# Kernel optimization log

Measured on AMD Instinct MI355X. Metric: run time of the kernel, lower is better.

The kernel has to match this reference:

```python
"""Two-layer interleaved hybrid bidirectional encoder trunk.

Layer 0: pre-RMSNorm -> multi-head latent attention (low-rank compressed q and kv,
decoupled rotary key shared across heads, non-causal) widened with a SiLU gate path
-> output projection -> residual add.
Layer 1: pre-RMSNorm -> order-2 Hyena operator (centred width-3 short conv on the
projections, two implicit long filters generated by a sine FFN over sinusoidal
position features times an exponential-decay window, each filter two-sided
(forward + backward lags) and applied by FFT with zero padding to 2L) widened
with a SiLU gate path -> output projection -> residual add.
Final RMSNorm.

Input  x: (BATCH, SEQ, D_MODEL) float32
Output  : (BATCH, SEQ, D_MODEL)
"""
import math
import jax, jax.numpy as jnp
from jax import lax

D_MODEL = 1024
BATCH = 32
SEQ = 2048
DEPTH = 2

N_MIXERS = 2
RMS_EPS = 1e-6

MLA_HEADS = 8
QK_NOPE_DIM = 128
QK_ROPE_DIM = 64
V_HEAD_DIM = 128
Q_LORA_RANK = 384
KV_LORA_RANK = 256
ROPE_THETA = 10000.0
Q_BLOCK = 128
MLA_WIDTH = MLA_HEADS * V_HEAD_DIM
MLA_QK_DIM = QK_NOPE_DIM + QK_ROPE_DIM
MLA_IN_WIDTH = Q_LORA_RANK + KV_LORA_RANK + QK_ROPE_DIM + MLA_WIDTH

HYENA_WIDTH = D_MODEL
HYENA_ORDER = 2
SHORT_CONV = 3
POS_EMB_DIM = 33
POS_BANDS = (POS_EMB_DIM - 1) // 2
FILTER_HIDDEN = 64
N_DIRS = 2
DECAY_TARGET = 1e-2
FAST_DECAY_PCT = 0.3
SLOW_DECAY_PCT = 1.5
MIN_DECAY = math.log(DECAY_TARGET) / SLOW_DECAY_PCT
MAX_DECAY = math.log(DECAY_TARGET) / FAST_DECAY_PCT
FILTER_OUT_GAIN = 0.05
HYENA_IN_WIDTH = (HYENA_ORDER + 1) * HYENA_WIDTH + HYENA_WIDTH


def rms_norm(x, g):
    xf = x.astype(jnp.float32)
    y = xf * lax.rsqrt(jnp.mean(xf * xf, axis=-1, keepdims=True) + RMS_EPS)
    return (y * g.astype(jnp.float32)).astype(x.dtype)


def rope_tables(L):
    inv = 1.0 / (ROPE_THETA ** (jnp.arange(0, QK_ROPE_DIM, 2, dtype=jnp.float32) / QK_ROPE_DIM))
    ang = jnp.arange(L, dtype=jnp.float32)[:, None] * inv[None, :]
    return jnp.cos(ang), jnp.sin(ang)


def apply_rope(x, cos, sin):
    xf = x.astype(jnp.float32)
    x1, x2 = xf[..., :QK_ROPE_DIM // 2], xf[..., QK_ROPE_DIM // 2:]
    out = jnp.concatenate([x1 * cos - x2 * sin, x1 * sin + x2 * cos], axis=-1)
    return out.astype(x.dtype)


def mla_mixer(h, w_in, q_norm, w_uq, kv_norm, w_ukv, w_out):
    B, L, _ = h.shape
    proj = h @ w_in
    s1 = Q_LORA_RANK
    s2 = s1 + KV_LORA_RANK
    s3 = s2 + QK_ROPE_DIM
    c_q, c_kv, k_pe, gate = proj[..., :s1], proj[..., s1:s2], proj[..., s2:s3], proj[..., s3:]
    q = (rms_norm(c_q, q_norm) @ w_uq).reshape(B, L, MLA_HEADS, MLA_QK_DIM)
    q_nope, q_pe = q[..., :QK_NOPE_DIM], q[..., QK_NOPE_DIM:]
    kv = (rms_norm(c_kv, kv_norm) @ w_ukv).reshape(B, L, MLA_HEADS, QK_NOPE_DIM + V_HEAD_DIM)
    k_nope, v = kv[..., :QK_NOPE_DIM], kv[..., QK_NOPE_DIM:]
    cos, sin = rope_tables(L)
    q_pe = apply_rope(q_pe, cos[:, None, :], sin[:, None, :])
    k_pe = apply_rope(k_pe, cos, sin)
    scale = MLA_QK_DIM ** -0.5
    n_blk = L // Q_BLOCK

    def to_blocks(t):
        return jnp.moveaxis(t.reshape(B, n_blk, Q_BLOCK, *t.shape[2:]), 1, 0)

    def attend(blk):
        qn, qp = blk
        s = (jnp.einsum('bqhd,bkhd->bhqk', qn, k_nope)
             + jnp.einsum('bqhr,bkr->bhqk', qp, k_pe))
        p = jax.nn.softmax(s.astype(jnp.float32) * scale, axis=-1).astype(v.dtype)
        return jnp.einsum('bhqk,bkhd->bqhd', p, v)

    o = lax.map(attend, (to_blocks(q_nope), to_blocks(q_pe)))
    o = jnp.moveaxis(o, 0, 1).reshape(B, L, MLA_WIDTH)
    return (o * jax.nn.silu(gate)) @ w_out


def hyena_filters(L, w1, b1, w2, b2, w3, b3, w4, freq):
    f32 = jnp.float32
    t = jnp.linspace(0.0, 1.0, L, dtype=f32)[:, None]
    w = 2.0 * math.pi * jnp.arange(L, dtype=f32) / L
    bands = jnp.linspace(1e-4, POS_BANDS - 1, POS_BANDS, dtype=f32)
    fw = w[:, None] * bands[None, :]
    z = jnp.concatenate([t, jnp.cos(fw), -jnp.sin(fw)], axis=-1)
    fr = freq.astype(f32)
    a = jnp.sin(fr * (z @ w1.astype(f32) + b1.astype(f32)))
    a = jnp.sin(fr * (a @ w2.astype(f32) + b2.astype(f32)))
    a = jnp.sin(fr * (a @ w3.astype(f32) + b3.astype(f32)))
    hf = (a @ w4.astype(f32)).reshape(L, HYENA_ORDER, N_DIRS, HYENA_WIDTH)
    deltas = jnp.abs(jnp.linspace(MIN_DECAY, MAX_DECAY, HYENA_WIDTH, dtype=f32))
    decay = jnp.exp(-t * deltas[None, :])
    return hf * decay[:, None, None, :]


def two_sided_kernel(h_fwd, h_bwd):
    return jnp.concatenate([h_fwd, jnp.zeros_like(h_fwd[:1]), h_bwd[:0:-1]], axis=0)


def bidir_long_conv(u, k, bias):
    L = u.shape[1]
    uf = u.astype(jnp.float32)
    spec = jnp.fft.rfft(uf, n=2 * L, axis=1) * jnp.fft.rfft(k, n=2 * L, axis=0)[None]
    y = jnp.fft.irfft(spec, n=2 * L, axis=1)[:, :L]
    return (y + uf * bias.astype(jnp.float32)).astype(u.dtype)


def hyena_mixer(h, w_in, conv_w, conv_b, filt_w1, filt_b1, filt_w2, filt_b2,
                filt_w3, filt_b3, filt_w4, filt_freq, filt_bias, w_out):
    B, L, _ = h.shape
    proj = h @ w_in
    u, gate = proj[..., :(HYENA_ORDER + 1) * HYENA_WIDTH], proj[..., (HYENA_ORDER + 1) * HYENA_WIDTH:]
    pad = SHORT_CONV // 2
    up = jnp.pad(u, ((0, 0), (pad, pad), (0, 0)))
    u = conv_b + sum(up[:, j:j + L] * conv_w[j] for j in range(SHORT_CONV))
    x1 = u[..., :HYENA_WIDTH]
    x2 = u[..., HYENA_WIDTH:2 * HYENA_WIDTH]
    v = u[..., 2 * HYENA_WIDTH:]
    filt = hyena_filters(L, filt_w1, filt_b1, filt_w2, filt_b2, filt_w3, filt_b3, filt_w4, filt_freq)
    z = v
    for n, g_n in enumerate((x1, x2)):
        k = two_sided_kernel(filt[:, n, 0], filt[:, n, 1])
        z = g_n * bidir_long_conv(z, k, filt_bias[n])
    return (z * jax.nn.silu(gate)) @ w_out


def setup_inputs(seed: int = 0) -> dict:
    key = jax.random.key(seed)
    ks = iter(jax.random.split(key, 32))
    f32 = jnp.float32

    def nrm(shape, scale):
        return jax.random.normal(next(ks), shape, f32) * scale

    def gain(n):
        return jnp.ones((n,), f32) + nrm((n,), 0.01)

    d = D_MODEL
    return {
        "x": nrm((BATCH, SEQ, d), 1.0),
        "l0_norm": gain(d),
        "l0_w_in": nrm((d, MLA_IN_WIDTH), d ** -0.5),
        "l0_q_norm": gain(Q_LORA_RANK),
        "l0_w_uq": nrm((Q_LORA_RANK, MLA_HEADS * MLA_QK_DIM), Q_LORA_RANK ** -0.5),
        "l0_kv_norm": gain(KV_LORA_RANK),
        "l0_w_ukv": nrm((KV_LORA_RANK, MLA_HEADS * (QK_NOPE_DIM + V_HEAD_DIM)), KV_LORA_RANK ** -0.5),
        "l0_w_out": nrm((MLA_WIDTH, d), MLA_WIDTH ** -0.5),
        "l1_norm": gain(d),
        "l1_w_in": nrm((d, HYENA_IN_WIDTH), d ** -0.5),
        "l1_conv_w": nrm((SHORT_CONV, (HYENA_ORDER + 1) * HYENA_WIDTH), SHORT_CONV ** -0.5),
        "l1_conv_b": nrm(((HYENA_ORDER + 1) * HYENA_WIDTH,), 0.02),
        "l1_filt_w1": nrm((POS_EMB_DIM, FILTER_HIDDEN), POS_EMB_DIM ** -0.5),
        "l1_filt_b1": nrm((FILTER_HIDDEN,), 0.1),
        "l1_filt_w2": nrm((FILTER_HIDDEN, FILTER_HIDDEN), FILTER_HIDDEN ** -0.5),
        "l1_filt_b2": nrm((FILTER_HIDDEN,), 0.1),
        "l1_filt_w3": nrm((FILTER_HIDDEN, FILTER_HIDDEN), FILTER_HIDDEN ** -0.5),
        "l1_filt_b3": nrm((FILTER_HIDDEN,), 0.1),
        "l1_filt_w4": nrm((FILTER_HIDDEN, HYENA_ORDER * N_DIRS * HYENA_WIDTH), FILTER_OUT_GAIN * FILTER_HIDDEN ** -0.5),
        "l1_filt_freq": jnp.ones((FILTER_HIDDEN,), f32) + nrm((FILTER_HIDDEN,), 0.1),
        "l1_filt_bias": nrm((HYENA_ORDER, HYENA_WIDTH), 0.2),
        "l1_w_out": nrm((HYENA_WIDTH, d), HYENA_WIDTH ** -0.5),
        "final_norm": gain(d),
    }


def reference(x, l0_norm, l0_w_in, l0_q_norm, l0_w_uq, l0_kv_norm, l0_w_ukv, l0_w_out,
              l1_norm, l1_w_in, l1_conv_w, l1_conv_b, l1_filt_w1, l1_filt_b1, l1_filt_w2,
              l1_filt_b2, l1_filt_w3, l1_filt_b3, l1_filt_w4, l1_filt_freq, l1_filt_bias,
              l1_w_out, final_norm):
    mixers = (mla_mixer, hyena_mixer)
    layers = (
        (l0_norm, (l0_w_in, l0_q_norm, l0_w_uq, l0_kv_norm, l0_w_ukv, l0_w_out)),
        (l1_norm, (l1_w_in, l1_conv_w, l1_conv_b, l1_filt_w1, l1_filt_b1, l1_filt_w2, l1_filt_b2,
                   l1_filt_w3, l1_filt_b3, l1_filt_w4, l1_filt_freq, l1_filt_bias, l1_w_out)),
    )
    h = x
    for i in range(DEPTH):
        g, params = layers[i]
        h = h + mixers[i % N_MIXERS](rms_norm(h, g), *params)
    return rms_norm(h, final_norm)
```

## Files before the change

kernel.hip:

```cpp
#include <hip/hip_runtime.h>
#include <hip/hip_cooperative_groups.h>
#include <cstdio>
#include <cstdint>
namespace cg = cooperative_groups;

#define LAS __attribute__((address_space(3)))
typedef unsigned short bf16_t;
typedef short bf16x8 __attribute__((ext_vector_type(8)));
typedef short s16x4 __attribute__((ext_vector_type(4)));
typedef float f32x4 __attribute__((ext_vector_type(4)));
typedef float f32x16 __attribute__((ext_vector_type(16)));
typedef unsigned u32x4 __attribute__((ext_vector_type(4)));
typedef unsigned u32x2 __attribute__((ext_vector_type(2)));

constexpr int DM = 1024, NB = 32, SEQ = 2048, NTOK = NB * SEQ;
constexpr int NHEAD = 8, QKD = 192, NOPE = 128, ROPE = 64, VD = 128, QR = 384, KVR = 256;
constexpr int N0P = 1792;
constexpr float RMS_EPS = 1e-6f;

constexpr size_t MiB = 1u << 20;
constexpr size_t WS_W0   = 0;
constexpr size_t WS_WUQ  = 4 * MiB;
constexpr size_t WS_WUKV = 6 * MiB;
constexpr size_t WS_WO0  = 7 * MiB;
// ... 276 lines not shown
#pragma unroll
  for (int r = 0; r < 16; ++r) p0[r] = fmaf(p0[r], Cq, mnC);
#pragma unroll
  for (int r = 0; r < 16; ++r) p1[r] = fmaf(p1[r], Cq, mnC);
#pragma unroll
  for (int r = 0; r < 16; ++r) p0[r] = __builtin_amdgcn_exp2f(p0[r]);
}
__device__ __forceinline__ void finishSM(f32x16& p0, f32x16& p1, float alpha, float& l_reg, bf16x8& pa0, bf16x8& pa1, bf16x8& pa2, bf16x8& pa3) {
#pragma unroll
  for (int r = 0; r < 16; ++r) p1[r] = __builtin_amdgcn_exp2f(p1[r]);
  float ps = 0;
#pragma unroll
  for (int r = 0; r < 16; ++r) ps += p0[r];
#pragma unroll
  for (int r = 0; r < 16; ++r) ps += p1[r];
  { auto rr = __builtin_amdgcn_permlane32_swap(__float_as_uint(ps), __float_as_uint(ps), false, false);
    ps = __uint_as_float(rr[0]) + __uint_as_float(rr[1]); }
  l_reg = l_reg * alpha + ps;
#define PK4(P, BASE, OUT) do { unsigned a0 = cvtpk(P[BASE + 0], P[BASE + 1]), a1 = cvtpk(P[BASE + 2], P[BASE + 3]);   \
    unsigned b0 = cvtpk(P[BASE + 4], P[BASE + 5]), b1 = cvtpk(P[BASE + 6], P[BASE + 7]);                              \
    auto r0 = __builtin_amdgcn_permlane32_swap(a0, b0, false, false); auto r1 = __builtin_amdgcn_permlane32_swap(a1, b1, false, false); \
    u32x4 w = {r0[0], r1[0], r0[1], r1[1]}; OUT = *reinterpret_cast<bf16x8*>(&w); } while (0)
  PK4(p0, 0, pa0); PK4(p0, 8, pa1); PK4(p1, 0, pa2); PK4(p1, 8, pa3);
#undef PK4
}
__device__ __forceinline__ void qkt(f32x16& p0, f32x16& p1, const char* Kb, const bf16x8* qr, int an, int tn, int ap, int tp) {
  p0 = f32x16{}; p1 = f32x16{};
#pragma unroll
  for (int d0 = 0; d0 < 8; ++d0) { const int o = an + (((2 * d0) ^ tn) << 4);
    bf16x8 b0 = *reinterpret_cast<const bf16x8*>(Kb + o);
    bf16x8 b1 = *reinterpret_cast<const bf16x8*>(Kb + o + 32 * 256);
    p0 = __builtin_amdgcn_mfma_f32_32x32x16_bf16(b0, qr[d0], p0, 0, 0, 0);
    p1 = __builtin_amdgcn_mfma_f32_32x32x16_bf16(b1, qr[d0], p1, 0, 0, 0); }
#pragma unroll
  for (int d0 = 0; d0 < 4; ++d0) { const int o = ap + (((2 * d0) ^ tp) << 4);
    bf16x8 b0 = *reinterpret_cast<const bf16x8*>(Kb + o);
    bf16x8 b1 = *reinterpret_cast<const bf16x8*>(Kb + o + 32 * 128);
    p0 = __builtin_amdgcn_mfma_f32_32x32x16_bf16(b0, qr[8 + d0], p0, 0, 0, 0);
    p1 = __builtin_amdgcn_mfma_f32_32x32x16_bf16(b1, qr[8 + d0], p1, 0, 0, 0); }
}
__device__ __forceinline__ int v_st(int k, int c) { const int kk = (k & ~0xC) | ((k & 4) << 1) | ((k & 8) >> 1); return ((kk >> 3) * 4 + (c >> 5)) * 512 + ((kk & 7) * 32 + (c & 31)) * 2; }
__device__ __forceinline__ int v_rd_base(int lane) { return ((lane & 3) << 3) | (((lane >> 2) & 3) << 6) | (((lane >> 4) & 1) << 5) | (((lane >> 5) & 1) << 8); }
constexpr int v_rd_off(int d0, int ks, int half) { return d0 * 512 + ks * 4096 + half * 2048; }
template <int OFF> __device__ __forceinline__ s16x4 tr_read(int vb) {
  s16x4 r; asm volatile("ds_read_b64_tr_b16 %0, %1 offset:%2" : "=&v"(r) : "v"(vb), "i"(OFF) : "memory"); return r;
}
template <int D0> __device__ __forceinline__ void pv_one(f32x16& od, int vb, bf16x8 pa0, bf16x8 pa1, bf16x8 pa2, bf16x8 pa3) {
  const s16x4 l0 = tr_read<v_rd_off(D0, 0, 0)>(vb), h0 = tr_read<v_rd_off(D0, 0, 1)>(vb), l1 = tr_read<v_rd_off(D0, 1, 0)>(vb), h1 = tr_read<v_rd_off(D0, 1, 1)>(vb);
  const s16x4 l2 = tr_read<v_rd_off(D0, 2, 0)>(vb), h2 = tr_read<v_rd_off(D0, 2, 1)>(vb), l3 = tr_read<v_rd_off(D0, 3, 0)>(vb), h3 = tr_read<v_rd_off(D0, 3, 1)>(vb);
  asm volatile("s_waitcnt lgkmcnt(0)" ::: "memory"); SBAR();
#define PK(L, H) (bf16x8){L[0], L[1], L[2], L[3], H[0], H[1], H[2], H[3]}
  od = __builtin_amdgcn_mfma_f32_32x32x16_bf16(pa0, PK(l0, h0), od, 0, 0, 0);
  od = __builtin_amdgcn_mfma_f32_32x32x16_bf16(pa1, PK(l1, h1), od, 0, 0, 0);
  od = __builtin_amdgcn_mfma_f32_32x32x16_bf16(pa2, PK(l2, h2), od, 0, 0, 0);
  od = __builtin_amdgcn_mfma_f32_32x32x16_bf16(pa3, PK(l3, h3), od, 0, 0, 0);
#undef PK
}
__device__ __forceinline__ void pv_d0(f32x16* o, int vb, bf16x8 pa0, bf16x8 pa1, bf16x8 pa2, bf16x8 pa3) {
  pv_one<0>(o[0], vb, pa0, pa1, pa2, pa3); pv_one<1>(o[1], vb, pa0, pa1, pa2, pa3); pv_one<2>(o[2], vb, pa0, pa1, pa2, pa3); pv_one<3>(o[3], vb, pa0, pa1, pa2, pa3);
}

__device__ __forceinline__ int v_src(int p, int l) { const int sub = 2 * p + (l >> 5), wq = l & 31, kk = (sub >> 2) * 8 + (wq >> 2), c = (sub & 3) * 32 + (wq & 3) * 8, k = (kk & ~0xC) | ((kk & 4) << 1) | ((kk & 8) >> 1); return k * 2048 + 128 + c; }
__device__ __forceinline__ void attn_unit(const bf16_t* __restrict__ Qb, const bf16_t* __restrict__ KVh, const bf16_t* __restrict__ KPb,
                                          const bf16_t* __restrict__ SGb, bf16_t* __restrict__ OGb, const float* __restrict__ ssqq, char* lds, LAS unsigned char* ldsl) {
  constexpr int LDQ = 1536, LDK = 2048, seq = SEQ;
  int tid_o = threadIdx.x; asm volatile("" : "+v"(tid_o));
  const int tid = tid_o, wid = __builtin_amdgcn_readfirstlane(tid >> 6), lane = tid & 63, r32 = lane & 31, hi = lane >> 5;
  float* ws = (float*)(lds + LDS_WS) + wid * 64; float* li_l = ws; float* al_l = ws + 32;
  float m_reg = -1e30f, l_reg = 0; f32x16 o[4] = {}; bf16x8 qr[12];
  const float rq = __builtin_amdgcn_rsqf(ssqq[wid * QBLK + r32] * (1.f / 384.f) + RMS_EPS);
  const bf16_t* Qw = Qb + (long)(wid * QBLK + r32) * LDQ + hi * 8;
#pragma unroll
  for (int d0 = 0; d0 < 12; ++d0) qr[d0] = *reinterpret_cast<const bf16x8*>(Qw + d0 * 16);
  int on0, on1, opp, ov0, ov1;
  { const int r0 = 8 * wid + (lane >> 4), r1 = r0 + 4, c16 = lane & 15;
    on0 = r0 * LDK + ((c16 ^ (r0 & 7)) << 3); on1 = r1 * LDK + ((c16 ^ (r1 & 7)) << 3);
    const int rp = 8 * wid + (lane >> 3), c8 = lane & 7; opp = rp * 64 + ((c8 ^ ((rp >> 1) & 7)) << 3);
    ov0 = v_src(2 * wid, lane); ov1 = v_src(2 * wid + 1, lane);
  }
  const int an = r32 * 256, tn = hi ^ (r32 & 7), ap = BUF_KP + r32 * 128, tp = hi ^ ((r32 >> 1) & 7);
  const int vrd = BUF_V + v_rd_base(lane);
  const int ldsb = (int)(uintptr_t)lds;
#define DMA1(gp_, off_) __builtin_amdgcn_global_load_lds((const unsigned*)(gp_), (LAS unsigned*)(ldsl + (off_)), 16, 0, 0)
#define DMA_TILE(k0, bo) do { const bf16_t* kb_ = KVh + (size_t)(k0) * LDK; const bf16_t* pb_ = KPb + (size_t)(k0) * 64; const int bw_ = (bo); \
    DMA1(kb_ + on0, bw_ + BUF_KN + wid * 2048); DMA1(kb_ + on1, bw_ + BUF_KN + wid * 2048 + 1024); DMA1(pb_ + opp, bw_ + BUF_KP + wid * 1024); \
    DMA1(kb_ + ov0, bw_ + BUF_V + wid * 2048); DMA1(kb_ + ov1, bw_ + BUF_V + wid * 2048 + 1024); } while (0)
#define WAITBAR(N) do { asm volatile("s_waitcnt vmcnt(" #N ")\n\ts_barrier" ::: "memory"); SBAR(); } while (0)
#define RESC(a) do { if (__any((a) < 1.f)) { if (hi == 0) al_l[r32] = (a); asm volatile("s_waitcnt lgkmcnt(0)" ::: "memory"); \
    _Pragma("unroll") for (int d = 0; d < 4; ++d) _Pragma("unroll") for (int r = 0; r < 16; ++r) o[d][r] *= al_l[crow(r, hi)]; } } while (0)
  f32x16 pA0, pA1, pB0, pB1; float mnA, mnB, alA, alB; bf16x8 pa0, pa1, pa2, pa3; constexpr int NT = seq / KVBLK;
  int bprv = 0, bcur = BUF_BYTES, bnxt = 2 * BUF_BYTES;
  DMA_TILE(0, 0); DMA_TILE(KVBLK, BUF_BYTES);
  WAITBAR(5);
  qkt(pA0, pA1, lds, qr, an, tn, ap, tp); partialSM(pA0, pA1, m_reg, mnA, alA, rq);
  WAITBAR(0);
  DMA_TILE(2 * KVBLK, 2 * BUF_BYTES);
#define STEP(P0_, P1_, mnP, alP, Q0_, Q1_, alQ, t_) do { \
    SBAR(); qkt(P0_, P1_, lds + bcur, qr, an, tn, ap, tp); \
    finishSM(Q0_, Q1_, alQ, l_reg, pa0, pa1, pa2, pa3); SBAR(); \
    pv_d0(o, ldsb + bprv + vrd, pa0, pa1, pa2, pa3); partialSM(P0_, P1_, m_reg, mnP, alP, rq); \
    RESC(alP); \
    WAITBAR(0);                                                      \
    if ((t_) + 2 < NT) DMA_TILE(((t_) + 2) * KVBLK, bprv); \
    { const int x_ = bprv; bprv = bcur; bcur = bnxt; bnxt = x_; } } while (0)
  for (int j = 1; j + 1 < NT; j += 2) {
    STEP(pB0, pB1, mnB, alB, pA0, pA1, alA, j);
    STEP(pA0, pA1, mnA, alA, pB0, pB1, alB, j + 1);
  }
  SBAR(); qkt(pB0, pB1, lds + bcur, qr, an, tn, ap, tp);
  finishSM(pA0, pA1, alA, l_reg, pa0, pa1, pa2, pa3); SBAR();
  pv_d0(o, ldsb + bprv + vrd, pa0, pa1, pa2, pa3); partialSM(pB0, pB1, m_reg, mnB, alB, rq);
  RESC(alB);
  finishSM(pB0, pB1, alB, l_reg, pa0, pa1, pa2, pa3); SBAR();
  pv_d0(o, ldsb + bcur + vrd, pa0, pa1, pa2, pa3);
  if (hi == 0) li_l[r32] = l_reg; asm volatile("s_waitcnt lgkmcnt(0)" ::: "memory");
  __syncthreads();
  int tid2 = tid; asm volatile("" : "+v"(tid2));
  const int wid2 = tid2 >> 6, lane2 = tid2 & 63;
  char* ost = lds + wid2 * 8704;
#pragma unroll
  for (int r = 0; r < 16; ++r) { const int orow = crow(r, hi); const float rl = __builtin_amdgcn_rcpf(li_l[orow]);
#pragma unroll
    for (int d0 = 0; d0 < 4; ++d0) *(bf16_t*)(ost + orow * 272 + (d0 * 32 + r32) * 2) = f2bf(o[d0][r] * rl); }
  asm volatile("s_waitcnt lgkmcnt(0)" ::: "memory");
  const int wrow = wid2 * QBLK;
#pragma unroll 2
  for (int k = 0; k < 8; ++k) { const int p = lane2 + 64 * k, row = p >> 4, pc = p & 15; const int idx = (wrow + row) * 1024 + pc * 8;
    const u32x4 ov = *(const u32x4*)(ost + row * 272 + pc * 16); const u32x4 sg = *(const u32x4*)(SGb + idx);
    u32x4 w; w.x = cvtpk(bflo(ov.x) * bflo(sg.x), bfhi(ov.x) * bfhi(sg.x)); w.y = cvtpk(bflo(ov.y) * bflo(sg.y), bfhi(ov.y) * bfhi(sg.y));
    w.z = cvtpk(bflo(ov.z) * bflo(sg.z), bfhi(ov.z) * bfhi(sg.z)); w.w = cvtpk(bflo(ov.w) * bflo(sg.w), bfhi(ov.w) * bfhi(sg.w));
    *(u32x4*)(OGb + idx) = w; }
  __syncthreads();
#undef DMA1
#undef DMA_TILE
#undef WAITBAR
#undef STEP
#undef RESC
}
}

namespace hy {
constexpr int GENW_BYTES = 4608;
constexpr int BPITCH = 528;
constexpr int BS_BYTES = 32 * BPITCH;
constexpr int LDS_GEN = 0, LDS_BS = 8 * GENW_BYTES;
constexpr int LDS_TOTAL = LDS_BS + 2 * BS_BYTES;
constexpr int EPITCH_W = 32 * 536;
__device__ __forceinline__ int crow(int r, int hi) { return (r & 3) + 8 * (r >> 2) + 4 * hi; }

template <bool SC>
__device__ __forceinline__ void conv_channel(const bf16_t* __restrict__ gen, const bf16_t* src, float w0, float w1, float w2, float cb,
                                             const bf16_t* __restrict__ mul, float mw0, float mw1, float mw2, float mb, bf16_t* dst, char* lds, bool do_epi = true) {
  int tid = threadIdx.x; asm volatile("" : "+v"(tid));
  const int wid = __builtin_amdgcn_readfirstlane(tid >> 6), lane = tid & 63, n32 = lane & 31, g = lane >> 5;
  char* genl = lds + LDS_GEN + wid * GENW_BYTES;
  { const bf16_t* gs = gen + (1792 - 256 * wid);
#pragma unroll
    for (int k = 0; k < 5; ++k) { const int pi = lane + 64 * k; if (pi < 288) *(u32x4*)(genl + pi * 16) = *(const u32x4*)(gs + pi * 8); } }
  const int sn = tid >> 4, sp = tid & 15;
  const int soff = sn * SEQ + sp * 8;
  u32x4 st_v[2]; unsigned short st_prev[2] = {0, 0}, st_next[2] = {0, 0};
#define CLOAD(ch) do { _Pragma("unroll") for (int h_ = 0; h_ < 2; ++h_) { const int s0_ = (ch) * 256 + h_ * 128 + sp * 8; st_v[h_] = *(const u32x4*)(src + soff + (ch) * 256 + h_ * 128); \
    if (SC) { st_prev[h_] = (s0_ > 0) ? src[soff + (ch) * 256 + h_ * 128 - 1] : (unsigned short)0; st_next[h_] = (s0_ + 8 < SEQ) ? src[soff + (ch) * 256 + h_ * 128 + 8] : (unsigned short)0; } } } while (0)
#define CWRITE(buf) do { _Pragma("unroll") for (int h_ = 0; h_ < 2; ++h_) { u32x4 w_ = st_v[h_]; if (SC) { float p_[10]; p_[0] = bf2f(st_prev[h_]); p_[9] = bf2f(st_next[h_]); \
      p_[1] = bflo(w_.x); p_[2] = bfhi(w_.x); p_[3] = bflo(w_.y); p_[4] = bfhi(w_.y); p_[5] = bflo(w_.z); p_[6] = bfhi(w_.z); p_[7] = bflo(w_.w); p_[8] = bfhi(w_.w); \
      float o_[8]; _Pragma("unroll") for (int k_ = 0; k_ < 8; ++k_) o_[k_] = fmaf(w0, p_[k_], fmaf(w1, p_[k_ + 1], fmaf(w2, p_[k_ + 2], cb))); \
      w_.x = cvtpk(o_[0], o_[1]); w_.y = cvtpk(o_[2], o_[3]); w_.z = cvtpk(o_[4], o_[5]); w_.w = cvtpk(o_[6], o_[7]); } \
    *(u32x4*)(lds + LDS_BS + (buf) * BS_BYTES + sn * BPITCH + h_ * 256 + sp * 16) = w_; } } while (0)
#ifndef CONV_REP_MAIN
#define CONV_REP_MAIN 1
#endif
  f32x16 acc[8];
  for (int rep_ = 0; rep_ < CONV_REP_MAIN; ++rep_) {
  CLOAD(0); CWRITE(0);
  const int e_l = 255 + 8 * g - n32;
  const char* abase = genl + ((e_l & ~1) * 2);
  const unsigned ash = (unsigned)(e_l & 1) * 16u;
#define AFRAG(dst_, dprime) do { const unsigned* ap_ = (const unsigned*)(abase + (dprime) * 2); \
    const unsigned d0_ = ap_[0], d1_ = ap_[1], d2_ = ap_[2], d3_ = ap_[3], d4_ = ap_[4]; \
    u32x4 f_; f_.x = __builtin_amdgcn_alignbit(d1_, d0_, ash); f_.y = __builtin_amdgcn_alignbit(d2_, d1_, ash); f_.z = __builtin_amdgcn_alignbit(d3_, d2_, ash); f_.w = __builtin_amdgcn_alignbit(d4_, d3_, ash); \
    dst_ = __builtin_bit_cast(bf16x8, f_); } while (0)
#pragma unroll
  for (int m = 0; m < 8; ++m) acc[m] = f32x16{};
  bf16x8 ring[8][2];
  __syncthreads();
#pragma unroll
  for (int q = 1; q < 8; ++q) { AFRAG(ring[q][0], 32 * (q - 8)); AFRAG(ring[q][1], 32 * (q - 8) + 16); }
  const char* bbase = lds + LDS_BS + n32 * BPITCH + g * 16;
  for (int it8 = 0; it8 < 8; ++it8) {
    if (it8 + 1 < 8) CLOAD(it8 + 1);
    __builtin_amdgcn_sched_barrier(0);
    const char* bb = bbase + (it8 & 1) * BS_BYTES;
#pragma unroll
    for (int ii = 0; ii < 8; ++ii) {
      const int dp = 32 * (it8 * 8 + ii);
      AFRAG(ring[ii][0], dp); AFRAG(ring[ii][1], dp + 16);
      const bf16x8 b0 = *(const bf16x8*)(bb + ii * 64), b1 = *(const bf16x8*)(bb + ii * 64 + 32);
#pragma unroll
      for (int m = 0; m < 8; ++m) {
        acc[m] = __builtin_amdgcn_mfma_f32_32x32x16_bf16(ring[(ii - m) & 7][0], b0, acc[m], 0, 0, 0);
        acc[m] = __builtin_amdgcn_mfma_f32_32x32x16_bf16(ring[(ii - m) & 7][1], b1, acc[m], 0, 0, 0);
      }
    }
    if (it8 + 1 < 8) CWRITE((it8 + 1) & 1);
    __syncthreads();
  }
  }
  if (!do_epi) return;
  int tid2 = tid; asm volatile("" : "+v"(tid2));
  const int wid2 = __builtin_amdgcn_readfirstlane(tid2 >> 6), lane2 = tid2 & 63, n2 = lane2 & 31, g2 = lane2 >> 5;
  char* et = lds + wid2 * EPITCH_W;
  const int tw0 = 256 * wid2;
  { u32x4 rv[16];
#pragma unroll
    for (int k = 0; k < 16; ++k) { const int pi = lane2 + 64 * k, rn = pi >> 5, pp = pi & 31; rv[k] = *(const u32x4*)(mul + rn * SEQ + tw0 + pp * 8); }
    unsigned short hv = 0;
    if (g2 == 0) { if (tw0 > 0) hv = mul[n2 * SEQ + tw0 - 1]; } else { if (tw0 + 256 < SEQ) hv = mul[n2 * SEQ + tw0 + 256]; }
#pragma unroll
    for (int k = 0; k < 16; ++k) { const int pi = lane2 + 64 * k, rn = pi >> 5, pp = pi & 31; u32x2* d = (u32x2*)(et + rn * 536 + 8 + pp * 16); d[0] = (u32x2){rv[k].x, rv[k].y}; d[1] = (u32x2){rv[k].z, rv[k].w}; }
    *(unsigned short*)(et + n2 * 536 + (g2 ? 520 : 6)) = hv; }
  asm volatile("s_waitcnt lgkmcnt(0)" ::: "memory");
#pragma unroll
  for (int m = 0; m < 8; ++m)
#pragma unroll
    for (int q = 0; q < 4; ++q) {
      const int tl = 32 * m + 8 * q + 4 * g2;
      char* ep = et + n2 * 536 + 8 + tl * 2;
      const u32x2 pv = *(const u32x2*)ep;
      const float pm1 = bf2f(*(const unsigned short*)(ep - 2)), pp4 = bf2f(*(const unsigned short*)(ep + 8));
      const float p0 = bflo(pv.x), p1 = bfhi(pv.x), p2 = bflo(pv.y), p3 = bfhi(pv.y);
      const float x0 = fmaf(mw0, pm1, fmaf(mw1, p0, fmaf(mw2, p1, mb))), x1 = fmaf(mw0, p0, fmaf(mw1, p1, fmaf(mw2, p2, mb)));
      const float x2 = fmaf(mw0, p1, fmaf(mw1, p2, fmaf(mw2, p3, mb))), x3 = fmaf(mw0, p2, fmaf(mw1, p3, fmaf(mw2, pp4, mb)));
#ifdef PROBE_ROUND_Y
      _Pragma("unroll") for (int e_ = 0; e_ < 4; ++e_) acc[m][4 * q + e_] = bf2f(f2bf(acc[m][4 * q + e_]));
#endif
      acc[m][4 * q + 0] *= x0; acc[m][4 * q + 1] *= x1; acc[m][4 * q + 2] *= x2; acc[m][4 * q + 3] *= x3;
    }
  asm volatile("s_waitcnt lgkmcnt(0)" ::: "memory");
#pragma unroll
  for (int m = 0; m < 8; ++m)
#pragma unroll
    for (int q = 0; q < 4; ++q) {
      const int tl = 32 * m + 8 * q + 4 * g2;
      u32x2 ov; ov.x = cvtpk(acc[m][4 * q + 0], acc[m][4 * q + 1]); ov.y = cvtpk(acc[m][4 * q + 2], acc[m][4 * q + 3]);
      *(u32x2*)(et + n2 * 536 + 8 + tl * 2) = ov;
    }
  asm volatile("s_waitcnt lgkmcnt(0)" ::: "memory");
#pragma unroll
  for (int k = 0; k < 16; ++k) { const int pi = lane2 + 64 * k, rn = pi >> 5, pp = pi & 31; const u32x2* d = (const u32x2*)(et + rn * 536 + 8 + pp * 16);
    const u32x2 a0 = d[0], a1 = d[1]; *(u32x4*)(dst + rn * SEQ + tw0 + pp * 8) = (u32x4){a0.x, a0.y, a1.x, a1.y}; }
  __syncthreads();
#undef CLOAD
#undef CWRITE
#undef AFRAG
}
}

#define XB_TMO      128
#define XB_XCNT(j)  (256  + 64 * (j))
#define XB_XSUB(j)  (1280 + 64 * (j))
#define XB_XGEN(j)  (2304 + 64 * (j))
#define XB_TOP      3328
#define XB_TOPGEN   3392
#define XCD_BAR_WORDS 3456
#define XB_SPIN_CAP (1u << 18)

__device__ __forceinline__ unsigned xb_ld(unsigned* p)              { return __hip_atomic_load(p, __ATOMIC_RELAXED, __HIP_MEMORY_SCOPE_AGENT); }
__device__ __forceinline__ unsigned xb_add(unsigned* p, unsigned v) { return __hip_atomic_fetch_add(p, v, __ATOMIC_RELAXED, __HIP_MEMORY_SCOPE_AGENT); }
__device__ __forceinline__ unsigned xb_xcc_id() { return (unsigned)__builtin_amdgcn_s_getreg((3 << 11) | 20) & 0xFu; }
#define XB_SPIN(cond, bar) do { unsigned _sp = 0; while (cond) { __builtin_amdgcn_s_sleep(1); \
    if ((++_sp & 255u) == 0u) { if (xb_ld(&(bar)[XB_TMO])) break; if (_sp > XB_SPIN_CAP) { atomicAdd(&(bar)[XB_TMO], 1u); break; } } } } while (0)

struct XcdBarrier {
    unsigned* bar; unsigned x;
    volatile LAS unsigned* st;
};

__device__ __forceinline__ XcdBarrier xcd_barrier_post(unsigned* bar, volatile LAS unsigned* st) {
    XcdBarrier b; b.bar = bar; b.x = xb_xcc_id(); b.st = st;
    if (threadIdx.x == 0) (void)xb_add(&bar[XB_XCNT(b.x)], 1u);
    return b;
}
__device__ __forceinline__ void xcd_barrier_complete(unsigned* bar, unsigned x, unsigned& nloc, unsigned& nx) {
    const unsigned G = gridDim.x * gridDim.y * gridDim.z;
    unsigned sum, cnt, mine, sp = 0u;
    for (;;) {
        sum = 0u; cnt = 0u; mine = 0u;
#pragma unroll
        for (unsigned j = 0; j < 16; ++j) { const unsigned c = xb_ld(&bar[XB_XCNT(j)]); sum += c; cnt += (c > 0u) ? 1u : 0u; mine = (j == x) ? c : mine; }
        if (sum == G) break;
        __builtin_amdgcn_s_sleep(1);
        if ((++sp & 255u) == 0u) { if (xb_ld(&bar[XB_TMO])) break; if (sp > XB_SPIN_CAP) { atomicAdd(&bar[XB_TMO], 1u); break; } }
    }
    nloc = mine > 0u ? mine : 1u; nx = cnt > 0u ? cnt : 1u;
}

__device__ __forceinline__ void xcd_barrier(const XcdBarrier& b) {
    asm volatile("s_waitcnt vmcnt(0)" ::: "memory");
    __syncthreads();
    if (threadIdx.x == 0) {
        unsigned* bar = b.bar;
        __builtin_amdgcn_s_waitcnt(0);
        unsigned nloc = b.st[0], nx = b.st[1];
        if (nloc == 0u) { xcd_barrier_complete(bar, b.x, nloc, nx); b.st[0] = nloc; b.st[1] = nx; }
        const unsigned old = xb_add(&bar[XB_XSUB(b.x)], 1u);
        const unsigned gen = old / nloc;
        if (old + 1u == (gen + 1u) * nloc) {
            __builtin_amdgcn_fence(__ATOMIC_RELEASE, "agent");
            asm volatile("s_waitcnt vmcnt(0)" ::: "memory");
            const unsigned og = xb_add(&bar[XB_TOP], 1u);
            const unsigned tg = og / nx;
            if (og + 1u == (tg + 1u) * nx) xb_add(&bar[XB_TOPGEN], 1u);
            else XB_SPIN(xb_ld(&bar[XB_TOPGEN]) == tg, bar);
            __builtin_amdgcn_fence(__ATOMIC_ACQUIRE, "agent");
            xb_add(&bar[XB_XGEN(b.x)], 1u);
            asm volatile("s_waitcnt vmcnt(0)" ::: "memory");
        } else {
            XB_SPIN(xb_ld(&bar[XB_XGEN(b.x)]) == gen, bar);
            __builtin_amdgcn_fence(__ATOMIC_ACQUIRE, "agent");
            asm volatile("s_waitcnt vmcnt(0)" ::: "memory");
        }
    }
    __syncthreads();
}

#ifndef PH_MASK
#define PH_MASK 0xFFFF
#endif
#define PH(n) (((PH_MASK) >> (n)) & 1)
#ifndef REP_MASK
#define REP_MASK 0
#endif
#define NREP(n) (1 + (((REP_MASK) >> (n)) & 1))
struct Args { const float* in[23]; float* out; unsigned char* ws; };

enum { I_X = 0, I_L0N, I_L0WIN, I_L0QN, I_L0WUQ, I_L0KVN, I_L0WUKV, I_L0WOUT, I_L1N, I_L1WIN, I_L1CW, I_L1CB, I_FW1, I_FB1, I_FW2, I_FB2, I_FW3, I_FB3, I_FW4, I_FFREQ, I_FBIAS, I_L1WOUT, I_FN };

__device__ __forceinline__ int wmap(int which, int n) {
    if (which == 0) {
        if (n < 640) return n;
        if (n < 704) { const int s = n - 640, q = s >> 3, e = s & 7; return 640 + ((e < 4) ? (4 * q + e) : (32 + 4 * q + (e - 4))); }
        if (n < 768) return -1;
        return n - 64;
    }
    if (which == 1) {
        const int h = n / 192, j = n % 192;
        if (j < 128) return n;
        const int s = j - 128, q = s >> 3, e = s & 7; return h * 192 + 128 + ((e < 4) ? (4 * q + e) : (32 + 4 * q + (e - 4)));
    }
    return n;
}
__device__ __forceinline__ void transpose_item(const float* __restrict__ W, int K, int Nsrc, int Ndst, bf16_t* __restrict__ WT, int which, float* scr, int item, int lane, const float* __restrict__ kgain = nullptr) {
    const int nblk = Ndst / 32, kb = item / nblk, nb = item % nblk, k0 = 64 * kb, n0 = 32 * nb;
    const int sc = wmap(which, n0 + (lane & 31));
#pragma unroll 8
    for (int i = 0; i < 32; ++i) { const int kk = 2 * i + (lane >> 5); const float gk = kgain ? kgain[k0 + kk] : 1.f; scr[kk * 33 + (lane & 31)] = (sc >= 0) ? W[(size_t)(k0 + kk) * Nsrc + sc] * gk : 0.f; }
    asm volatile("s_waitcnt lgkmcnt(0)" ::: "memory");
    const int c = lane & 7;
#pragma unroll
    for (int j = 0; j < 4; ++j) { const int n = (lane >> 3) + 8 * j; const float* s = scr + (8 * c) * 33 + n;
        u32x4 o; o.x = cvtpk(s[0 * 33], s[1 * 33]); o.y = cvtpk(s[2 * 33], s[3 * 33]); o.z = cvtpk(s[4 * 33], s[5 * 33]); o.w = cvtpk(s[6 * 33], s[7 * 33]);
        *(u32x4*)(WT + (size_t)(n0 + n) * K + k0 + 8 * c) = o; }
    asm volatile("s_waitcnt lgkmcnt(0)" ::: "memory");
}
template <bool TO_BF16>
__device__ __forceinline__ void rms_rows4(const float* xrow, const float* __restrict__ gain, void* orow, int lane) {
    f32x4 v[4][4]; float s[4];
#pragma unroll
    for (int r = 0; r < 4; ++r)
#pragma unroll
        for (int j = 0; j < 4; ++j) v[r][j] = ((const f32x4*)(xrow + r * 1024) + lane)[64 * j];
#pragma unroll
    for (int r = 0; r < 4; ++r) { s[r] = 0.f;
#pragma unroll
        for (int j = 0; j < 4; ++j) s[r] += (v[r][j].x * v[r][j].x + v[r][j].y * v[r][j].y) + (v[r][j].z * v[r][j].z + v[r][j].w * v[r][j].w); }
#pragma unroll
    for (int o = 1; o < 64; o <<= 1) {
#pragma unroll
        for (int r = 0; r < 4; ++r) s[r] += __shfl_xor(s[r], o); }
    f32x4 gg[4];
#pragma unroll
    for (int j = 0; j < 4; ++j) gg[j] = ((const f32x4*)gain + lane)[64 * j];
#pragma unroll
    for (int r = 0; r < 4; ++r) { const float rinv = 1.f / sqrtf(s[r] * (1.f / 1024.f) + RMS_EPS);
#pragma unroll
        for (int j = 0; j < 4; ++j) { const f32x4 y = v[r][j] * rinv * gg[j];
            if (TO_BF16) { u32x2 w; w.x = cvtpk(y.x, y.y); w.y = cvtpk(y.z, y.w); ((u32x2*)((bf16_t*)orow + r * 1024) + lane)[64 * j] = w; }
            else ((f32x4*)((float*)orow + r * 1024) + lane)[64 * j] = y; } }
}

__device__ __forceinline__ void filter_item(const Args& A, int t0, bf16_t* __restrict__ gen, float* sm) {
    const int tid = threadIdx.x;
    float* z = sm;
    float* a = sm + 288;
    float* b = sm + 288 + 512;
    const float* w1 = A.in[I_FW1]; const float* b1 = A.in[I_FB1]; const float* w2 = A.in[I_FW2]; const float* b2 = A.in[I_FB2];
    const float* w3 = A.in[I_FW3]; const float* b3 = A.in[I_FB3]; const float* w4 = A.in[I_FW4]; const float* fr = A.in[I_FFREQ]; const float* fbias = A.in[I_FBIAS];
    __syncthreads();
// ... 221 lines not shown
```

Baseline: 3.373 ms.

## Switch Hyena Toeplitz conv MFMA from 32x32x16 to 16x16x32 tiles

Recasts the Toeplitz-matrix convolution inner loop to use 16x16x32 bf16 MFMA with a 16-entry ring of generator fragments and two 16-channel column tiles per step, instead of 32x32x16 with an 8-entry ring of paired fragments. The epilogue's accumulator-to-token mapping is updated to match the new output layout. The aim is to better match the sliding Toeplitz structure and reduce instruction latency and register pressure, at the cost of twice as many MFMA issues and more A-fragment construction. A scheduling barrier is added per inner step.

```diff
diff --git a/kernel.hip b/kernel.hip
--- a/kernel.hip
+++ b/kernel.hip
@@ -452,7 +452,7 @@
 __device__ __forceinline__ void conv_channel(const bf16_t* __restrict__ gen, const bf16_t* src, float w0, float w1, float w2, float cb,
                                              const bf16_t* __restrict__ mul, float mw0, float mw1, float mw2, float mb, bf16_t* dst, char* lds, bool do_epi = true) {
   int tid = threadIdx.x; asm volatile("" : "+v"(tid));
-  const int wid = __builtin_amdgcn_readfirstlane(tid >> 6), lane = tid & 63, n32 = lane & 31, g = lane >> 5;
+  const int wid = __builtin_amdgcn_readfirstlane(tid >> 6), lane = tid & 63, i16 = lane & 15, g4 = lane >> 4;
   char* genl = lds + LDS_GEN + wid * GENW_BYTES;
   { const bf16_t* gs = gen + (1792 - 256 * wid);
 #pragma unroll
@@ -470,10 +470,10 @@
 #ifndef CONV_REP_MAIN
 #define CONV_REP_MAIN 1
 #endif
-  f32x16 acc[8];
+  f32x4 acc[16][2];
   for (int rep_ = 0; rep_ < CONV_REP_MAIN; ++rep_) {
   CLOAD(0); CWRITE(0);
-  const int e_l = 255 + 8 * g - n32;
+  const int e_l = 255 + 8 * g4 - i16;
   const char* abase = genl + ((e_l & ~1) * 2);
   const unsigned ash = (unsigned)(e_l & 1) * 16u;
 #define AFRAG(dst_, dprime) do { const unsigned* ap_ = (const unsigned*)(abase + (dprime) * 2); \
@@ -481,12 +481,12 @@
     u32x4 f_; f_.x = __builtin_amdgcn_alignbit(d1_, d0_, ash); f_.y = __builtin_amdgcn_alignbit(d2_, d1_, ash); f_.z = __builtin_amdgcn_alignbit(d3_, d2_, ash); f_.w = __builtin_amdgcn_alignbit(d4_, d3_, ash); \
     dst_ = __builtin_bit_cast(bf16x8, f_); } while (0)
 #pragma unroll
-  for (int m = 0; m < 8; ++m) acc[m] = f32x16{};
-  bf16x8 ring[8][2];
+  for (int m = 0; m < 16; ++m) { acc[m][0] = (f32x4){0.f, 0.f, 0.f, 0.f}; acc[m][1] = (f32x4){0.f, 0.f, 0.f, 0.f}; }
+  bf16x8 ring[16];
   __syncthreads();
 #pragma unroll
-  for (int q = 1; q < 8; ++q) { AFRAG(ring[q][0], 32 * (q - 8)); AFRAG(ring[q][1], 32 * (q - 8) + 16); }
-  const char* bbase = lds + LDS_BS + n32 * BPITCH + g * 16;
+  for (int q = 1; q < 15; ++q) AFRAG(ring[q], 16 * (q - 16));
+  const char* bbase = lds + LDS_BS + i16 * BPITCH + g4 * 16;
   for (int it8 = 0; it8 < 8; ++it8) {
     if (it8 + 1 < 8) CLOAD(it8 + 1);
     __builtin_amdgcn_sched_barrier(0);
@@ -494,13 +494,14 @@
 #pragma unroll
     for (int ii = 0; ii < 8; ++ii) {
       const int dp = 32 * (it8 * 8 + ii);
-      AFRAG(ring[ii][0], dp); AFRAG(ring[ii][1], dp + 16);
-      const bf16x8 b0 = *(const bf16x8*)(bb + ii * 64), b1 = *(const bf16x8*)(bb + ii * 64 + 32);
-#pragma unroll
-      for (int m = 0; m < 8; ++m) {
-        acc[m] = __builtin_amdgcn_mfma_f32_32x32x16_bf16(ring[(ii - m) & 7][0], b0, acc[m], 0, 0, 0);
-        acc[m] = __builtin_amdgcn_mfma_f32_32x32x16_bf16(ring[(ii - m) & 7][1], b1, acc[m], 0, 0, 0);
+      AFRAG(ring[(2 * ii + 15) & 15], dp - 16); AFRAG(ring[(2 * ii) & 15], dp);
+      const bf16x8 b0 = *(const bf16x8*)(bb + ii * 64), b1 = *(const bf16x8*)(bb + ii * 64 + 16 * BPITCH);
+#pragma unroll
+      for (int m = 0; m < 16; ++m) {
+        acc[m][0] = __builtin_amdgcn_mfma_f32_16x16x32_bf16(ring[(2 * ii - m) & 15], b0, acc[m][0], 0, 0, 0);
+        acc[m][1] = __builtin_amdgcn_mfma_f32_16x16x32_bf16(ring[(2 * ii - m) & 15], b1, acc[m][1], 0, 0, 0);
       }
+      __builtin_amdgcn_sched_barrier(0);
     }
     if (it8 + 1 < 8) CWRITE((it8 + 1) & 1);
     __syncthreads();
@@ -508,7 +509,7 @@
   }
   if (!do_epi) return;
   int tid2 = tid; asm volatile("" : "+v"(tid2));
-  const int wid2 = __builtin_amdgcn_readfirstlane(tid2 >> 6), lane2 = tid2 & 63, n2 = lane2 & 31, g2 = lane2 >> 5;
+  const int wid2 = __builtin_amdgcn_readfirstlane(tid2 >> 6), lane2 = tid2 & 63, n2 = lane2 & 31, g2 = lane2 >> 5, i2 = lane2 & 15, q2 = lane2 >> 4;
   char* et = lds + wid2 * EPITCH_W;
   const int tw0 = 256 * wid2;
   { u32x4 rv[16];
@@ -521,29 +522,29 @@
     *(unsigned short*)(et + n2 * 536 + (g2 ? 520 : 6)) = hv; }
   asm volatile("s_waitcnt lgkmcnt(0)" ::: "memory");
 #pragma unroll
-  for (int m = 0; m < 8; ++m)
-#pragma unroll
-    for (int q = 0; q < 4; ++q) {
-      const int tl = 32 * m + 8 * q + 4 * g2;
-      char* ep = et + n2 * 536 + 8 + tl * 2;
+  for (int m = 0; m < 16; ++m)
+#pragma unroll
+    for (int nt = 0; nt < 2; ++nt) {
+      const int tl = 16 * m + 4 * q2;
+      char* ep = et + (i2 + 16 * nt) * 536 + 8 + tl * 2;
       const u32x2 pv = *(const u32x2*)ep;
       const float pm1 = bf2f(*(const unsigned short*)(ep - 2)), pp4 = bf2f(*(const unsigned short*)(ep + 8));
       const float p0 = bflo(pv.x), p1 = bfhi(pv.x), p2 = bflo(pv.y), p3 = bfhi(pv.y);
       const float x0 = fmaf(mw0, pm1, fmaf(mw1, p0, fmaf(mw2, p1, mb))), x1 = fmaf(mw0, p0, fmaf(mw1, p1, fmaf(mw2, p2, mb)));
       const float x2 = fmaf(mw0, p1, fmaf(mw1, p2, fmaf(mw2, p3, mb))), x3 = fmaf(mw0, p2, fmaf(mw1, p3, fmaf(mw2, pp4, mb)));
 #ifdef PROBE_ROUND_Y
-      _Pragma("unroll") for (int e_ = 0; e_ < 4; ++e_) acc[m][4 * q + e_] = bf2f(f2bf(acc[m][4 * q + e_]));
+      _Pragma("unroll") for (int e_ = 0; e_ < 4; ++e_) acc[m][nt][e_] = bf2f(f2bf(acc[m][nt][e_]));
 #endif
-      acc[m][4 * q + 0] *= x0; acc[m][4 * q + 1] *= x1; acc[m][4 * q + 2] *= x2; acc[m][4 * q + 3] *= x3;
+      acc[m][nt][0] *= x0; acc[m][nt][1] *= x1; acc[m][nt][2] *= x2; acc[m][nt][3] *= x3;
     }
   asm volatile("s_waitcnt lgkmcnt(0)" ::: "memory");
 #pragma unroll
-  for (int m = 0; m < 8; ++m)
-#pragma unroll
-    for (int q = 0; q < 4; ++q) {
-      const int tl = 32 * m + 8 * q + 4 * g2;
-      u32x2 ov; ov.x = cvtpk(acc[m][4 * q + 0], acc[m][4 * q + 1]); ov.y = cvtpk(acc[m][4 * q + 2], acc[m][4 * q + 3]);
-      *(u32x2*)(et + n2 * 536 + 8 + tl * 2) = ov;
+  for (int m = 0; m < 16; ++m)
+#pragma unroll
+    for (int nt = 0; nt < 2; ++nt) {
+      const int tl = 16 * m + 4 * q2;
+      u32x2 ov; ov.x = cvtpk(acc[m][nt][0], acc[m][nt][1]); ov.y = cvtpk(acc[m][nt][2], acc[m][nt][3]);
+      *(u32x2*)(et + (i2 + 16 * nt) * 536 + 8 + tl * 2) = ov;
     }
   asm volatile("s_waitcnt lgkmcnt(0)" ::: "memory");
 #pragma unroll
```

Result: no change. 3.332 ms (-1.2%).
